# Kernel tuning notes

Hardware: AMD Instinct MI355X
Metric: run time of the kernel (lower is better)

## Reference

```python
"""Hybrid parallel-head-group backbone for a diffusion / flow-matching generator.

Each of DEPTH layers: adaLN-modulated RMSNorm -> one combined input projection whose
columns are partitioned among three token mixers running side by side on the same
normalised input (differential attention | chunked spatial-gating MLP | multi-scale
pooling), outputs concatenated over head groups -> one output projection -> gated residual;
then adaLN-modulated RMSNorm -> squared-ReLU MLP -> gated residual. Context tokens form an
un-noised prefix sharing all layer weights, modulated by c_ctx, reading only context.

Inputs: x (BATCH, SEQ, D_MODEL), c (BATCH, D_MODEL), ctx (BATCH, CTX_LEN, D_MODEL),
c_ctx (D_MODEL,), per-layer parameters stacked on a leading DEPTH axis.
Output: latent stream (BATCH, SEQ, D_MODEL).
"""
import math
import jax, jax.numpy as jnp
from jax import lax
import numpy as np


D_MODEL = 1024
BATCH = 8
SEQ = 4096
DEPTH = 4

CTX_LEN = 256
GRID_W = 64
EPS = 1e-6

DA_HEADS = 4
DA_WIDTH = D_MODEL // 2
DA_HEAD_DIM = DA_WIDTH // (2 * DA_HEADS)
ROPE_BASE = 10000.0
Q_BLOCK = 128

CM_GROUPS = 4
CM_WIDTH = D_MODEL // 4
CM_GROUP_DIM = CM_WIDTH // CM_GROUPS
CHUNK = 128

POOL_WINDOWS = (2, 4, 8, 16)
PL_WIDTH = D_MODEL // 4
PL_GROUP_DIM = PL_WIDTH // len(POOL_WINDOWS)

MIX_WIDTH = DA_WIDTH + CM_WIDTH + PL_WIDTH
IN_WIDTH = 3 * DA_WIDTH + 2 * CM_WIDTH + PL_WIDTH
D_FF = 4 * D_MODEL


def rmsnorm(x, g):
    xf = x.astype(jnp.float32)
    y = xf * lax.rsqrt(jnp.mean(xf * xf, axis=-1, keepdims=True) + EPS)
    return (y * g.astype(jnp.float32)).astype(x.dtype)


def modulation(cond, w_ada, b_ada):
    m = jax.nn.silu(cond) @ w_ada + b_ada
    return jnp.split(m, 6, axis=-1)


def modulate(h, shift, scale):
    return h * (1 + scale) + shift


def axial_rope_tables(n_tokens):
    n_rows = n_tokens // GRID_W
    row = jnp.repeat(jnp.arange(n_rows), GRID_W).astype(jnp.float32)
    col = jnp.tile(jnp.arange(GRID_W), n_rows).astype(jnp.float32)
    n_freq = DA_HEAD_DIM // 4
    inv = ROPE_BASE ** (-jnp.arange(n_freq, dtype=jnp.float32) / n_freq)
    ang = jnp.stack([row[:, None] * inv, col[:, None] * inv], axis=1)
    return jnp.cos(ang), jnp.sin(ang)


def apply_axial_rope(x, cos, sin):
    n_freq = x.shape[-1] // 4
    xs = x.astype(jnp.float32).reshape(x.shape[:-1] + (2, 2, n_freq))
    x1 = xs[..., 0, :]
    x2 = xs[..., 1, :]
    c = cos[None, :, None, None]
    s = sin[None, :, None, None]
    out = jnp.stack([x1 * c - x2 * s, x2 * c + x1 * s], axis=-2)
    return out.reshape(x.shape).astype(x.dtype)


def diff_attention(q, k, v, lam):
    scale = DA_HEAD_DIM ** -0.5
    s = jnp.einsum('bqhjd,bkhjd->bhjqk', q, k).astype(jnp.float32) * scale
    p = jax.nn.softmax(s, axis=-1)
    a = p[:, :, 0] - lam * p[:, :, 1]
    return jnp.einsum('bhqk,bkhe->bqhe', a.astype(v.dtype), v)


def latent_diff_attention(ql, kl, vl, kc, vc, lam):
    b, t, h, _, d = ql.shape
    k = jnp.concatenate([kc, kl], axis=1)
    v = jnp.concatenate([vc, vl], axis=1)
    nb = t // Q_BLOCK
    qb = jnp.moveaxis(ql.reshape(b, nb, Q_BLOCK, h, 2, d), 1, 0)
    out = lax.map(lambda qblk: diff_attention(qblk, k, v, lam), qb)
    return jnp.moveaxis(out, 0, 1).reshape(b, t, h, 2 * d)


def chunk_spatial_gating(u, v, g_v, w_s, b_s):
    b, t, _ = v.shape
    n = t // CHUNK
    vn = rmsnorm(v.reshape(b, t, CM_GROUPS, CM_GROUP_DIM), g_v.reshape(CM_GROUPS, CM_GROUP_DIM))
    vn = vn.reshape(b, n, CHUNK, CM_GROUPS, CM_GROUP_DIM)
    vm = jnp.einsum('gpq,bnqgc->bnpgc', w_s, vn) + b_s.T[:, :, None]
    return u * vm.reshape(b, t, CM_WIDTH)


def multiscale_pool(x, w_pool, s_pool):
    b, t, _ = x.shape
    xg = x.reshape(b, t, len(POOL_WINDOWS), PL_GROUP_DIM)
    pos = jnp.arange(t)
    outs = []
    for gi, w in enumerate(POOL_WINDOWS):
        xs = xg[:, :, gi].astype(jnp.float32)
        cs = jnp.concatenate([jnp.zeros_like(xs[:, :1]), jnp.cumsum(xs, axis=1)], axis=1)
        lo = jnp.clip(pos - w // 2, 0, t)
        hi = jnp.clip(pos + (w - w // 2), 0, t)
        mean = (cs[:, hi] - cs[:, lo]) / (hi - lo).astype(jnp.float32)[None, :, None]
        outs.append(mean - xs)
    d = jnp.stack(outs, axis=2).astype(x.dtype)
    y = jnp.einsum('btgc,gce->btge', d, w_pool).reshape(b, t, PL_WIDTH)
    return y * s_pool


def split_projection(h, w_in):
    z = h @ w_in
    b, t, _ = z.shape
    cuts = np.cumsum([DA_WIDTH, DA_WIDTH, DA_WIDTH, CM_WIDTH, CM_WIDTH])
    q, k, v, u, gv, p = jnp.split(z, [int(i) for i in cuts], axis=-1)
    q = q.reshape(b, t, DA_HEADS, 2, DA_HEAD_DIM)
    k = k.reshape(b, t, DA_HEADS, 2, DA_HEAD_DIM)
    v = v.reshape(b, t, DA_HEADS, 2 * DA_HEAD_DIM)
    return q, k, v, u, gv, p


def merge_heads(a, g_sub, lam_init, u, gv, p, g_v, w_s, b_s, w_pool, s_pool, w_out):
    b, t = a.shape[:2]
    a = (rmsnorm(a, g_sub) * (1 - lam_init)).reshape(b, t, DA_WIDTH)
    m_b = chunk_spatial_gating(u, gv, g_v, w_s, b_s)
    m_c = multiscale_pool(p, w_pool, s_pool)
    return jnp.concatenate([a, m_b, m_c], axis=-1) @ w_out


def sq_relu_mlp(h, w1, w2):
    return jnp.square(jax.nn.relu(h @ w1)) @ w2


def setup_inputs(seed: int = 0) -> dict:
    key = jax.random.key(seed)
    ks = jax.random.split(key, 24)
    f32 = jnp.float32
    nrm = lambda k, shape: jax.random.normal(k, shape, f32)
    L = DEPTH
    return {
        'x': nrm(ks[0], (BATCH, SEQ, D_MODEL)),
        'c': nrm(ks[1], (BATCH, D_MODEL)),
        'ctx': nrm(ks[2], (BATCH, CTX_LEN, D_MODEL)),
        'c_ctx': nrm(ks[3], (D_MODEL,)),
        'w_ada': nrm(ks[4], (L, D_MODEL, 6 * D_MODEL)) * (0.5 * D_MODEL ** -0.5),
        'b_ada': nrm(ks[5], (L, 6 * D_MODEL)) * 0.02,
        'g_norm_mix': 1.0 + 0.02 * nrm(ks[6], (L, D_MODEL)),
        'g_norm_mlp': 1.0 + 0.02 * nrm(ks[7], (L, D_MODEL)),
        'w_in': nrm(ks[8], (L, D_MODEL, IN_WIDTH)) * D_MODEL ** -0.5,
        'lam_q1': 0.1 * nrm(ks[9], (L, DA_HEAD_DIM)),
        'lam_k1': 0.1 * nrm(ks[10], (L, DA_HEAD_DIM)),
        'lam_q2': 0.1 * nrm(ks[11], (L, DA_HEAD_DIM)),
        'lam_k2': 0.1 * nrm(ks[12], (L, DA_HEAD_DIM)),
        'g_subln': 1.0 + 0.02 * nrm(ks[13], (L, 2 * DA_HEAD_DIM)),
        'g_vnorm': 1.0 + 0.02 * nrm(ks[14], (L, CM_WIDTH)),
        'w_spatial': nrm(ks[15], (L, CM_GROUPS, CHUNK, CHUNK)) * CHUNK ** -0.5,
        'b_spatial': 1.0 + 0.02 * nrm(ks[16], (L, CM_GROUPS, CHUNK)),
        'w_pool': nrm(ks[17], (L, len(POOL_WINDOWS), PL_GROUP_DIM, PL_GROUP_DIM)) * PL_GROUP_DIM ** -0.5,
        's_pool': 1.0 + 0.02 * nrm(ks[18], (L, PL_WIDTH)),
        'w_out': nrm(ks[19], (L, MIX_WIDTH, D_MODEL)) * MIX_WIDTH ** -0.5,
        'w1': nrm(ks[20], (L, D_MODEL, D_FF)) * D_MODEL ** -0.5,
        'w2': nrm(ks[21], (L, D_FF, D_MODEL)) * D_FF ** -0.5,
        'g_final': 1.0 + 0.02 * nrm(ks[22], (D_MODEL,)),
    }


def reference(x, c, ctx, c_ctx, w_ada, b_ada, g_norm_mix, g_norm_mlp, w_in,
              lam_q1, lam_k1, lam_q2, lam_k2, g_subln, g_vnorm, w_spatial, b_spatial,
              w_pool, s_pool, w_out, w1, w2, g_final):
    xl = x
    xc = ctx
    cos, sin = axial_rope_tables(xl.shape[1])
    for l in range(DEPTH):
        last = l == DEPTH - 1
        lam_init = 0.8 - 0.6 * math.exp(-0.3 * l)
        lam = (jnp.exp(jnp.sum(lam_q1[l].astype(jnp.float32) * lam_k1[l].astype(jnp.float32)))
               - jnp.exp(jnp.sum(lam_q2[l].astype(jnp.float32) * lam_k2[l].astype(jnp.float32)))
               + lam_init)
        sh1, sc1, gt1, sh2, sc2, gt2 = [m[:, None, :] for m in modulation(c, w_ada[l], b_ada[l])]
        csh1, csc1, cgt1, csh2, csc2, cgt2 = modulation(c_ctx, w_ada[l], b_ada[l])

        hl = modulate(rmsnorm(xl, g_norm_mix[l]), sh1, sc1)
        hc = modulate(rmsnorm(xc, g_norm_mix[l]), csh1, csc1)
        ql, kl, vl, ul, gvl, pl = split_projection(hl, w_in[l])
        qc, kc, vc, uc, gvc, pc = split_projection(hc, w_in[l])
        ql = apply_axial_rope(ql, cos, sin)
        kl = apply_axial_rope(kl, cos, sin)
        al = latent_diff_attention(ql, kl, vl, kc, vc, lam)
        mix_l = merge_heads(al, g_subln[l], lam_init, ul, gvl, pl, g_vnorm[l], w_spatial[l],
                            b_spatial[l], w_pool[l], s_pool[l], w_out[l])
        xl = xl + gt1 * mix_l
        if not last:
            ac = diff_attention(qc, kc, vc, lam)
            mix_c = merge_heads(ac, g_subln[l], lam_init, uc, gvc, pc, g_vnorm[l], w_spatial[l],
                                b_spatial[l], w_pool[l], s_pool[l], w_out[l])
            xc = xc + cgt1 * mix_c

        hl = modulate(rmsnorm(xl, g_norm_mlp[l]), sh2, sc2)
        xl = xl + gt2 * sq_relu_mlp(hl, w1[l], w2[l])
        if not last:
            hc = modulate(rmsnorm(xc, g_norm_mlp[l]), csh2, csc2)
            xc = xc + cgt2 * sq_relu_mlp(hc, w1[l], w2[l])
    return rmsnorm(xl, g_final)
```

## Files before the change

### kernel.hip

```cpp
#include <hip/hip_runtime.h>
#include <hip/hip_cooperative_groups.h>
#include <cstdio>
#include <cstdint>
namespace cg = cooperative_groups;
__device__ __forceinline__ int opaque_tid() { int t = threadIdx.x; asm volatile("" : "+v"(t)); return t; }
namespace pg8 {
#define PG8_LAS __attribute__((address_space(3)))
typedef unsigned short bf16_t;
typedef short bf16x8 __attribute__((ext_vector_type(8)));
typedef float f32x4 __attribute__((ext_vector_type(4)));
typedef unsigned u32x4 __attribute__((ext_vector_type(4)));
constexpr int BM = 256, BK = 64, HALF = 128, HTB = HALF * BK * 2  , STAGE_BYTES = 8 * HTB, NXCD = 8, WGM = 8;

__host__ __device__ __forceinline__ int lds_byte(int r, int c) { const int st = (r >> 4) * 2 + (c >> 5), rr = r & 15, cc = c & 31, ob = rr * 64 + cc * 2; return st * 1024 + (ob ^ (((ob >> 9) & 1) << 5)); }
__host__ __device__ __forceinline__ void stage_rc(int b, int& R, int& C) { const int st = b / 1024, sb = b % 1024, swz = sb ^ (((sb >> 9) & 1) << 5); R = (st >> 1) * 16 + swz / 64; C = (st & 1) * 32 + (swz % 64) / 2; }
__host__ __device__ __forceinline__ int perm32(int rho) { const int n = rho >> 4, i = rho & 15; return 8 * (i >> 2) + 4 * n + (i & 3); }

struct Unit { int pm, pn; };
struct Gemm { const bf16_t* A; const bf16_t* Bt; int M, N, K, ld; };

struct StaticOrder {
    int nM, nN, nwg, G, c;
    __host__ __device__ void init(int M, int N, int G_, int c_) { nM = M / BM; nN = N / BM; nwg = nM * nN; G = G_; c = c_; }
    __host__ __device__ bool next(int i, Unit& u) const {
// ... 240 lines not shown
        for (int ai = 0; ai < 2; ++ai)
#pragma unroll
            for (int m = 0; m < 4; ++m) {
                const int row = row0 + ai * 128 + m * 16;
                float rstd;
                { const f32x4* sp = (const f32x4*)(ssq + (size_t)row * 16); const f32x4 a = sp[0] + sp[1] + sp[2] + sp[3]; rstd = rsqrtf(((a[0] + a[1]) + (a[2] + a[3])) * (1.f / DM) + EPS); }
                f32x4 cs = {1.f, 1.f, 1.f, 1.f}, sn = {0.f, 0.f, 0.f, 0.f};
                if (rope) { const int pos = (wc & 1) ? (row & 63) : ((row >> 6) & 63); cs = *(const f32x4*)(cosT + pos * 16 + 4 * fq); sn = *(const f32x4*)(sinT + pos * 16 + 4 * fq); }
                bf16* rowp = Z + (size_t)row * INW + col0;
#pragma unroll
                for (int bj = 0; bj < 2; ++bj) {
                    const f32x4 x1 = acc[ai][bj][m][0] * rstd + bv[bj][0], x2 = acc[ai][bj][m][1] * rstd + bv[bj][1];
                    const f32x4 o1 = (x1 * cs - x2 * sn) * sc, o2 = (x2 * cs + x1 * sn) * sc;
                    *(u32x4*)(rowp + bj * 128) = (u32x4){cvtpk(o1[0], o1[1]), cvtpk(o1[2], o1[3]), cvtpk(o2[0], o2[1]), cvtpk(o2[2], o2[3])};
                }
            }
    }
};
struct EpiSqRelu {
    static constexpr bool PERM = true, AFTER_DRAIN = false;
    bf16* O; int ldc; const float* ssq; const float* bias;
    __device__ __forceinline__ void operator()(const pg8::f32x4 (&acc)[2][2][4][2], const pg8::Unit& u, int wr, int wc, int fr, int fq) const {
        const int row0 = u.pm * 256 + wr * 64 + fr, col0 = u.pn * 256 + wc * 32 + 8 * fq;
        const float* bp = bias + (size_t)((u.pm < ML / 256) ? (u.pm >> 4) : 8) * DFF + col0;
        f32x4 bv[2][2];
#pragma unroll
        for (int bj = 0; bj < 2; ++bj)
#pragma unroll
            for (int n = 0; n < 2; ++n) bv[bj][n] = *(const f32x4*)(bp + bj * 128 + n * 4);
#pragma unroll
        for (int ai = 0; ai < 2; ++ai)
#pragma unroll
            for (int m = 0; m < 4; ++m) { const int row = row0 + ai * 128 + m * 16; bf16* rowp = O + (size_t)row * ldc + col0;
                float rstd;
                { const f32x4* sp = (const f32x4*)(ssq + (size_t)row * 16); const f32x4 a = sp[0] + sp[1] + sp[2] + sp[3]; rstd = rsqrtf(((a[0] + a[1]) + (a[2] + a[3])) * (1.f / DM) + EPS); }
#pragma unroll
                for (int bj = 0; bj < 2; ++bj) {
                    f32x4 v0 = acc[ai][bj][m][0] * rstd + bv[bj][0], v1 = acc[ai][bj][m][1] * rstd + bv[bj][1];
#pragma unroll
                    for (int e = 0; e < 4; ++e) { const float a = fmaxf(v0[e], 0.f), b = fmaxf(v1[e], 0.f); v0[e] = a * a; v1[e] = b * b; }
                    u32x4 w; w.x = cvtpk(v0[0], v0[1]); w.y = cvtpk(v0[2], v0[3]); w.z = cvtpk(v1[0], v1[1]); w.w = cvtpk(v1[2], v1[3]);
                    *(u32x4*)(rowp + bj * 128) = w; } }
    }
};
#ifndef EPIRES_FENCE
#define EPIRES_FENCE
#endif
struct EpiRes {
    static constexpr bool PERM = true, AFTER_DRAIN = false;
    const void* srcL; _Float16* dstL; const void* srcC; _Float16* dstC; int src_f32; const float* gate;
    const float* nxt_g; const float* nxt_sc; bf16* XG; float* ssq;
    __device__ __forceinline__ void operator()(const pg8::f32x4 (&acc)[2][2][4][2], const pg8::Unit& u, int wr, int wc, int fr, int fq) const {
        const bool lat = u.pm < ML / 256;
        const int bidx = lat ? (u.pm >> 4) : 8;
        const float* g = gate + (size_t)bidx * 6144;
        const size_t rbase = lat ? 0 : (size_t)ML * DM;
        const float* src32 = (const float*)(lat ? srcL : srcC) - rbase; const _Float16* src16 = (const _Float16*)(lat ? srcL : srcC) - rbase;
        _Float16* dst = (lat ? dstL : dstC) - rbase;
        const int row0 = u.pm * 256 + wr * 64 + fr, col0 = u.pn * 256 + wc * 32 + 8 * fq;
        const bool has_next = nxt_g != nullptr;
        float ss[2][4];
#pragma unroll
        for (int ai = 0; ai < 2; ++ai)
#pragma unroll
            for (int m = 0; m < 4; ++m) ss[ai][m] = 0.f;
#pragma unroll
        for (int bj = 0; bj < 2; ++bj) { const int col = col0 + bj * 128;
            const f32x4 gv0 = *(const f32x4*)(g + col), gv1 = *(const f32x4*)(g + col + 4);
            f32x4 gm0 = {0.f, 0.f, 0.f, 0.f}, gm1 = {0.f, 0.f, 0.f, 0.f};
            if (has_next) { const float* sc = nxt_sc + (size_t)bidx * 6144 + col;
                gm0 = *(const f32x4*)(nxt_g + col) * (*(const f32x4*)sc + 1.f); gm1 = *(const f32x4*)(nxt_g + col + 4) * (*(const f32x4*)(sc + 4) + 1.f); }
#pragma unroll
            for (int ai = 0; ai < 2; ++ai)
#pragma unroll
                for (int m = 0; m < 4; ++m) { const size_t off = (size_t)(row0 + ai * 128 + m * 16) * DM + col;
                    f32x4 x0, x1;
                    if (src_f32) { x0 = *(const f32x4*)(src32 + off); x1 = *(const f32x4*)(src32 + off + 4); }
                    else { const u32x4 raw = *(const u32x4*)(src16 + off); const u32x2 lo = {raw[0], raw[1]}, hi2 = {raw[2], raw[3]};
                        x0 = __builtin_convertvector(__builtin_bit_cast(h16x4, lo), f32x4); x1 = __builtin_convertvector(__builtin_bit_cast(h16x4, hi2), f32x4); }
                    const f32x4 n0 = x0 + gv0 * acc[ai][bj][m][0], n1 = x1 + gv1 * acc[ai][bj][m][1];
                    { const u32x2 lo = __builtin_bit_cast(u32x2, __builtin_convertvector(n0, h16x4)), hi2 = __builtin_bit_cast(u32x2, __builtin_convertvector(n1, h16x4));
                      *(u32x4*)(dst + off) = (u32x4){lo[0], lo[1], hi2[0], hi2[1]}; }
                    if (has_next) { ss[ai][m] += ((n0[0] * n0[0] + n0[1] * n0[1]) + (n0[2] * n0[2] + n0[3] * n0[3])) + ((n1[0] * n1[0] + n1[1] * n1[1]) + (n1[2] * n1[2] + n1[3] * n1[3]));
                        const f32x4 y0 = n0 * gm0, y1 = n1 * gm1;
                        *(u32x4*)(XG + off) = (u32x4){cvtpk(y0[0], y0[1]), cvtpk(y0[2], y0[3]), cvtpk(y1[0], y1[1]), cvtpk(y1[2], y1[3])}; } }
        }
        if (has_next) {
#pragma unroll
            for (int ai = 0; ai < 2; ++ai)
#pragma unroll
                for (int m = 0; m < 4; ++m) { float v = ss[ai][m]; v += __shfl_xor(v, 16); v += __shfl_xor(v, 32);
                    if (fq == 0) ssq[(size_t)(row0 + ai * 128 + m * 16) * 16 + u.pn * 4 + wc] = v; }
        }
    }
};

struct EpiPartial {
    static constexpr bool PERM = false, AFTER_DRAIN = false;
    float* PART;
    __device__ __forceinline__ void operator()(const pg8::f32x4 (&acc)[2][2][4][2], const pg8::Unit& u, int wr, int wc, int fr, int fq) const {
        const int row0 = u.pm * 256 + wr * 64 + fr, col0 = u.pn * 256 + wc * 32 + 4 * fq;
#pragma unroll
        for (int ai = 0; ai < 2; ++ai)
#pragma unroll
            for (int m = 0; m < 4; ++m)
#pragma unroll
                for (int bj = 0; bj < 2; ++bj)
#pragma unroll
                    for (int n = 0; n < 2; ++n) *(f32x4*)(PART + (size_t)(row0 + ai * 128 + m * 16) * DM + col0 + bj * 128 + n * 16) = acc[ai][bj][m][n];
    }
};
struct OneUnit {
    pg8::Unit u0;
    __device__ __forceinline__ bool next(int i, pg8::Unit& u) const { if (i) return false; u = u0; return true; }
    __device__ __forceinline__ void a_ready(const pg8::Unit&) const {}
    __device__ __forceinline__ void done(const pg8::Unit&) const {}
};
__device__ __forceinline__ void ctx_finalize_phase(_Float16* XC, const float* PART, const float* gate8, const float* nxt_g, const float* nxt_sc8, bf16* H, float* ssq, int lane, int wave) {
    const int gw = blockIdx.x * 8 + wave, NGW = gridDim.x * 8;
    for (int row = gw; row < MC; row += NGW) {
        h16x4* xr = (h16x4*)(XC + (size_t)row * DM) + lane;
        f32x4 v[4]; float s = 0.f;
#pragma unroll
        for (int j = 0; j < 4; ++j) {
            f32x4 a = {0.f, 0.f, 0.f, 0.f};
#pragma unroll
            for (int ks = 0; ks < 8; ++ks) a += *((const f32x4*)(PART + ((size_t)ks * MC + row) * DM) + lane + 64 * j);
            v[j] = __builtin_convertvector(xr[64 * j], f32x4) + *((const f32x4*)gate8 + lane + 64 * j) * a; xr[64 * j] = __builtin_convertvector(v[j], h16x4);
            s += (v[j][0] * v[j][0] + v[j][1] * v[j][1]) + (v[j][2] * v[j][2] + v[j][3] * v[j][3]); }
        const float tot = wave_sum(s);
        u32x2* o = (u32x2*)(H + (size_t)(ML + row) * DM) + lane;
#pragma unroll
        for (int j = 0; j < 4; ++j) { const f32x4 y = v[j] * *((const f32x4*)nxt_g + lane + 64 * j) * (*((const f32x4*)nxt_sc8 + lane + 64 * j) + 1.f);
            u32x2 w; w.x = cvtpk(y[0], y[1]); w.y = cvtpk(y[2], y[3]); o[64 * j] = w; }
        if (lane < 16) ssq[(size_t)(ML + row) * 16 + lane] = (lane == 0) ? tot : 0.f;
    }
}

__device__ __forceinline__ void transpose_item(const float* W, int K, int N, bf16* WT, LAS float* scr, int item, int lane, int perm_lim = 0) {
    const int nblk = N / 32, kb = item / nblk, nb = item % nblk, k0 = 64 * kb, n0 = 32 * nb;
#pragma unroll 8
    for (int i = 0; i < 32; ++i) { const int kk = 2 * i + (lane >> 5); scr[kk * 33 + (lane & 31)] = W[(size_t)(k0 + kk) * N + n0 + (lane & 31)]; }
    asm volatile("s_waitcnt lgkmcnt(0)" ::: "memory");
    const int c = lane & 7;
#pragma unroll
    for (int j = 0; j < 4; ++j) { const int n = (lane >> 3) + 8 * j; const LAS float* s = scr + (8 * c) * 33 + n;
        u32x4 o; o.x = cvtpk(s[0 * 33], s[1 * 33]); o.y = cvtpk(s[2 * 33], s[3 * 33]); o.z = cvtpk(s[4 * 33], s[5 * 33]); o.w = cvtpk(s[6 * 33], s[7 * 33]);
        const int nn = (n0 < perm_lim) ? rope_perm32(n) : n;
        *(u32x4*)(WT + (size_t)(n0 + nn) * K + k0 + 8 * c) = o; }
    asm volatile("s_waitcnt lgkmcnt(0)" ::: "memory");
}

__device__ __forceinline__ void gemv9_item(const float* Wc, int ldw, const LAS float* vec, LAS float* red, float* outc, int ldo, const float* addb, int tid, int lane, int wave, bool perm = false);
__device__ __forceinline__ void prologue(const Params& P, LAS unsigned char* lds, int tid, int lane, int wave) {
    unsigned char* ws = P.ws;
    const int G = gridDim.x, gw = blockIdx.x * 8 + wave, NGW = G * 8;
    {
        LAS float* scr = (LAS float*)(lds + wave * 16384);
        constexpr int I_IN = (DM / 64) * (INW / 32), I_OUT = (DM / 64) * (DM / 32), I_1 = (DM / 64) * (DFF / 32), I_2 = (DFF / 64) * (DM / 32), I_P = 2;
        constexpr int PER_L = I_IN + I_OUT + I_1 + I_2 + 4 * I_P;
        for (int it = gw; it < DEPTH * PER_L; it += NGW) {
            const int l = it / PER_L; int r = it % PER_L;
            if (r < I_IN) { transpose_item(P.w_in + (size_t)l * DM * INW, DM, INW, (bf16*)(ws + OFF_WIN) + (size_t)l * INW * DM, scr, r, lane, 1024); continue; } r -= I_IN;
            if (r < I_OUT) { transpose_item(P.w_out + (size_t)l * DM * DM, DM, DM, (bf16*)(ws + OFF_WOUT) + (size_t)l * DM * DM, scr, r, lane); continue; } r -= I_OUT;
            if (r < I_1) { transpose_item(P.w1 + (size_t)l * DM * DFF, DM, DFF, (bf16*)(ws + OFF_W1) + (size_t)l * DFF * DM, scr, r, lane); continue; } r -= I_1;
            if (r < I_2) { transpose_item(P.w2 + (size_t)l * DFF * DM, DFF, DM, (bf16*)(ws + OFF_W2) + (size_t)l * DM * DFF, scr, r, lane); continue; } r -= I_2;
            const int g = r / I_P; r %= I_P;
            transpose_item(P.w_pool + (size_t)(l * 4 + g) * 4096, 64, 64, (bf16*)(ws + OFF_WPT) + (size_t)(l * 4 + g) * 4096, scr, r, lane);
        }
    }
    {
        bf16* wsp = (bf16*)(ws + OFF_WSP);
        for (int i = blockIdx.x * NTHR + tid; i < DEPTH * 4 * 128 * 128 / 4; i += G * NTHR) {
            const f32x4 v = *(const f32x4*)(P.w_sp + (size_t)i * 4); u32x2 o; o.x = cvtpk(v[0], v[1]); o.y = cvtpk(v[2], v[3]); *(u32x2*)(wsp + (size_t)i * 4) = o; }
    }
    if (blockIdx.x == (unsigned)(G - 1)) {
        float* cosT = (float*)(ws + OFF_TAB); float* sinT = cosT + 1024; float* lam = cosT + 2048;
        for (int idx = tid; idx < 1024; idx += NTHR) {
            const int pos = idx >> 4, i = idx & 15;
            const float inv = __builtin_amdgcn_exp2f(-(float)i * (13.287712379549449f / 16.0f));
            const double rev0 = (double)pos * (double)inv * 0.15915494309189535; const float rev = (float)(rev0 - floor(rev0));
            cosT[idx] = __builtin_amdgcn_cosf(rev); sinT[idx] = __builtin_amdgcn_sinf(rev);
        }
        if (tid < DEPTH) {
            const int l = tid; float s1 = 0.f, s2 = 0.f;
            for (int i = 0; i < 64; ++i) { s1 += P.lq1[l * 64 + i] * P.lk1[l * 64 + i]; s2 += P.lq2[l * 64 + i] * P.lk2[l * 64 + i]; }
            const float lam_init = 0.8f - 0.6f * expf(-0.3f * (float)l);
            lam[l] = expf(s1) - expf(s2) + lam_init;
        }
    }
    __syncthreads();
    {
        LAS float* vec = (LAS float*)lds; LAS float* red = (LAS float*)(lds + 1024 * 12 * 4);
        for (int i = tid; i < 9 * 1024; i += NTHR) { const int j = i >> 10, k = i & 1023; const float v = (j < 8) ? P.c[j * 1024 + k] : P.c_ctx[k]; vec[k * 12 + j] = v / (1.f + __expf(-v)); }
        __syncthreads();
        float* mod = (float*)(ws + OFF_MOD);
        for (int it = blockIdx.x; it < DEPTH * 96; it += G) {
            const int l = it / 96, n0 = (it % 96) * 64;
            gemv9_item(P.w_ada + (size_t)l * DM * 6144 + n0, 6144, vec, red, mod + (size_t)l * 9 * 6144 + n0, 6144, P.b_ada + l * 6144 + n0, tid, lane, wave);
        }
    }
}

__device__ __forceinline__ void gemv9_item(const float* Wc  , int ldw, const LAS float* vec, LAS float* red, float* outc  , int ldo, const float* addb  , int tid, int lane, int wave, bool perm) {
    float a[9];
#pragma unroll
    for (int j = 0; j < 9; ++j) a[j] = 0.f;
    const int k0 = wave * 128; const float* W = Wc + lane;
#pragma unroll 16
    for (int k = 0; k < 128; ++k) { const float w = W[(size_t)(k0 + k) * ldw];
        const LAS f32x4* vp = (const LAS f32x4*)(vec + (k0 + k) * 12); const f32x4 v0 = vp[0], v1 = vp[1], v2 = vp[2];
        a[0] += v0[0] * w; a[1] += v0[1] * w; a[2] += v0[2] * w; a[3] += v0[3] * w; a[4] += v1[0] * w; a[5] += v1[1] * w; a[6] += v1[2] * w; a[7] += v1[3] * w; a[8] += v2[0] * w; }
#pragma unroll
    for (int j = 0; j < 9; ++j) red[(wave * 9 + j) * 64 + lane] = a[j];
    __syncthreads();
    for (int idx = tid; idx < 576; idx += NTHR) { const int j = idx >> 6, ln = idx & 63; float sacc = 0.f;
#pragma unroll
        for (int w = 0; w < 8; ++w) sacc += red[(w * 9 + j) * 64 + ln];
        const int lo_ = perm ? ((ln & 32) + rope_perm32(ln & 31)) : ln;
        outc[(size_t)j * ldo + lo_] = sacc + (addb ? addb[ln] : 0.f); }
    __syncthreads();
}
__device__ __forceinline__ void prep_phase(const Params& P, LAS unsigned char* lds, int tid, int lane, int wave) {
    unsigned char* ws = P.ws;
    const float* mod = (const float*)(ws + OFF_MOD);
    LAS float* vec = (LAS float*)lds; LAS float* red = (LAS float*)(lds + 1024 * 12 * 4);
    for (int it = blockIdx.x; it < DEPTH * 100; it += gridDim.x) {
        const int l = it / 100, r = it % 100; const bool isin = r < 36; const int cb = isin ? r : r - 36;
        const float* sh = mod + (size_t)l * 9 * 6144 + (isin ? 0 : 3) * 1024;
        for (int i = tid; i < 9 * 1024; i += NTHR) { const int j = i >> 10, k = i & 1023; vec[k * 12 + j] = sh[(size_t)j * 6144 + k]; }
        __syncthreads();
        if (isin) gemv9_item(P.w_in + (size_t)l * DM * INW + cb * 64, INW, vec, red, (float*)(ws + OFF_BIN) + (size_t)l * 9 * INW + cb * 64, INW, nullptr, tid, lane, wave, cb * 64 < 1024);
        else gemv9_item(P.w1 + (size_t)l * DM * DFF + cb * 64, DFF, vec, red, (float*)(ws + OFF_B1) + (size_t)l * 9 * DFF + cb * 64, DFF, nullptr, tid, lane, wave);
    }
    const int gw = blockIdx.x * 8 + wave, NGW = gridDim.x * 8;
    bf16* H = (bf16*)(ws + OFF_H); float* ssq = (float*)(ws + OFF_SSQ);
    f32x4 gv[4];
#pragma unroll
    for (int j = 0; j < 4; ++j) gv[j] = *((const f32x4*)P.g_mix + lane + 64 * j);
    for (int row = gw; row < MT; row += NGW) {
        const float* xr = row < ML ? P.x + (size_t)row * DM : P.ctx + (size_t)(row - ML) * DM;
        const int bidx = row < ML ? (row >> 12) : 8;
        const float* sc = mod + (size_t)bidx * 6144 + 1024;
        f32x4 v[4]; float s = 0.f;
#pragma unroll
        for (int j = 0; j < 4; ++j) { v[j] = *((const f32x4*)xr + lane + 64 * j); s += (v[j][0] * v[j][0] + v[j][1] * v[j][1]) + (v[j][2] * v[j][2] + v[j][3] * v[j][3]); }
        const float tot = wave_sum(s);
        u32x2* o = (u32x2*)(H + (size_t)row * DM) + lane;
#pragma unroll
        for (int j = 0; j < 4; ++j) { const f32x4 scv = *((const f32x4*)sc + lane + 64 * j);
            const f32x4 y = v[j] * gv[j] * (scv + 1.f); u32x2 w; w.x = cvtpk(y[0], y[1]); w.y = cvtpk(y[2], y[3]); o[64 * j] = w; }
        if (lane < 16) ssq[(size_t)row * 16 + lane] = (lane == 0) ? tot : 0.f;
    }
}
__device__ __forceinline__ void final_norm_phase(const _Float16* xl, float* out, const float* g, int lane, int wave) {
    const int gw = blockIdx.x * 8 + wave, NGW = gridDim.x * 8;
    f32x4 gv[4];
#pragma unroll
    for (int j = 0; j < 4; ++j) gv[j] = *((const f32x4*)g + lane + 64 * j);
    for (int row = gw; row < ML; row += NGW) {
        const h16x4* xr = (const h16x4*)(xl + (size_t)row * DM) + lane; f32x4* orow = (f32x4*)(out + (size_t)row * DM) + lane;
        f32x4 v[4]; float s = 0.f;
#pragma unroll
        for (int j = 0; j < 4; ++j) { v[j] = __builtin_convertvector(xr[64 * j], f32x4); s += (v[j][0] * v[j][0] + v[j][1] * v[j][1]) + (v[j][2] * v[j][2] + v[j][3] * v[j][3]); }
        const float rstd = rsqrtf(wave_sum(s) * (1.f / DM) + EPS);
#pragma unroll
        for (int j = 0; j < 4; ++j) orow[64 * j] = v[j] * rstd * gv[j];
    }
}

constexpr int AT_KV = 0;
constexpr int AT_WS = 65536;
constexpr int AT_EX = 67584;
constexpr float THR = 8.f;

__device__ __forceinline__ void glds16(const void* gsrc, unsigned lds_dst) { unsigned keep;
    asm volatile("s_mov_b32 %0, m0\n\ts_mov_b32 m0, %2\n\ts_nop 0\n\tglobal_load_lds_dwordx4 %1, off\n\ts_mov_b32 m0, %0" : "=&s"(keep) : "v"(gsrc), "s"(lds_dst) : "memory"); }
__device__ __forceinline__ s16x4 vtr(const LAS unsigned char* p) { return __builtin_bit_cast(s16x4, __builtin_amdgcn_ds_read_tr16_b64_v4i16((LAS s16x4*)p)); }

__device__ __forceinline__ void attn_unit(const bf16* Z, bf16* MIX, int qrow0, int h, int ka, int nta, int kb, int ntb, float lam, float post, const float* gsub, LAS unsigned char* lds, int tid, int lane, int wave) {
    const int r32 = lane & 31, hi = lane >> 5, comp = wave >> 2, rg = wave & 3;
    const int NT = nta + ntb;
    const unsigned lds0 = (unsigned)(size_t)lds;
    unsigned ksrc[2], vsrc[2], kdst[2], vdst[2];
#pragma unroll
    for (int u = 0; u < 2; ++u) { const int bk = wave + 8 * u;
        { const int cmp = bk >> 3, j = bk & 7, kl = lane >> 3, c = (lane & 7) ^ kl; ksrc[u] = (unsigned)((8 * j + kl) * INW + 512 + h * 128 + cmp * 64 + c * 8); kdst[u] = (unsigned)(cmp * 8192 + j * 1024); }
        { const int db = bk >> 2, p = bk & 3, kl = lane >> 2, ch = lane & 3; vsrc[u] = (unsigned)((16 * p + kl) * INW + 1024 + h * 128 + db * 32 + ch * 8); vdst[u] = (unsigned)(32768 + db * 4096 + p * 1024); } }
#define AT_ROW(t) (((t) < nta) ? ka + 64 * (t) : kb + 64 * ((t) - nta))
#define AT_DMAK(t, buf) do { const bf16* rb_ = Z + (size_t)AT_ROW(t) * INW; _Pragma("unroll") for (int u = 0; u < 2; ++u) glds16(rb_ + ksrc[u], (unsigned)__builtin_amdgcn_readfirstlane(lds0 + (buf) * 16384 + kdst[u])); } while (0)
#define AT_DMAV(t, buf) do { const bf16* rb_ = Z + (size_t)AT_ROW(t) * INW; _Pragma("unroll") for (int u = 0; u < 2; ++u) glds16(rb_ + vsrc[u], (unsigned)__builtin_amdgcn_readfirstlane(lds0 + (buf) * 16384 + vdst[u])); } while (0)
#define AT_WAITBAR() do { asm volatile("s_waitcnt vmcnt(0)" ::: "memory"); __syncthreads(); } while (0)
    AT_DMAK(0, 0); AT_DMAK(1, 1); AT_DMAV(0, 0);
    bf16x8 qr[4];
    { const bf16* qp = Z + (size_t)(qrow0 + rg * 32 + r32) * INW + h * 128 + comp * 64 + hi * 8;
#pragma unroll
      for (int d0 = 0; d0 < 4; ++d0) qr[d0] = *(const bf16x8*)(qp + d0 * 16); }
    AT_WAITBAR();
    LAS float* wsf = (LAS float*)(lds + AT_WS) + wave * 64;
    f32x16 o[4];
#pragma unroll
    for (int d = 0; d < 4; ++d) o[d] = f32x16{};
    f32x16 negm = f32x16{};
    float mhat = 0.f, lsum = 0.f;
    const int koff = comp * 8192 + r32 * 128;
    const int voff = 32768 + ((lane >> 4) & 1) * 32 + (lane & 3) * 8 + (4 * hi + ((lane & 15) >> 2)) * 64;
    f32x16 C0, C1, P0, P1;
#define AT_ROWMAX(rm) do { float a_ = fmaxf(fmaxf(C0[0], C0[1]), C1[0]), b_ = fmaxf(fmaxf(C0[2], C0[3]), C1[1]); a_ = fmaxf(fmaxf(a_, C1[2]), C1[3]); \
        _Pragma("unroll") for (int r = 4; r < 16; r += 4) { a_ = fmaxf(fmaxf(a_, C0[r]), C0[r + 1]); b_ = fmaxf(fmaxf(b_, C0[r + 2]), C0[r + 3]); a_ = fmaxf(fmaxf(a_, C1[r]), C1[r + 1]); b_ = fmaxf(fmaxf(b_, C1[r + 2]), C1[r + 3]); } \
        rm = fmaxf(a_, b_); rm = fmaxf(rm, __shfl_xor(rm, 32)); } while (0)
    {
        const LAS unsigned char* kb_ = lds;
        C0 = negm; C1 = negm;
#pragma unroll
        for (int d0 = 0; d0 < 4; ++d0) { const int sw = (((2 * d0 + hi) ^ (r32 & 7)) << 4);
            C0 = __builtin_amdgcn_mfma_f32_32x32x16_bf16(*(const LAS bf16x8*)(kb_ + koff + sw), qr[d0], C0, 0, 0, 0);
            C1 = __builtin_amdgcn_mfma_f32_32x32x16_bf16(*(const LAS bf16x8*)(kb_ + koff + 32 * 128 + sw), qr[d0], C1, 0, 0, 0); }
        float rm; AT_ROWMAX(rm);
        mhat = rm;
#pragma unroll
        for (int r = 0; r < 16; ++r) { P0[r] = __builtin_amdgcn_exp2f(C0[r] - rm); P1[r] = __builtin_amdgcn_exp2f(C1[r] - rm); negm[r] = -mhat; }
    }
    __syncthreads();
    if (wave >= 4) __builtin_amdgcn_s_setprio(1);
    for (int t = 1; t < NT; ++t) {
        const LAS unsigned char* kb_ = lds + (t & 1) * 16384;
        const LAS unsigned char* vb_ = lds + ((t - 1) & 1) * 16384 + voff;
        if (t + 1 < NT) AT_DMAK(t + 1, (t + 1) & 1);
        AT_DMAV(t, t & 1);
        u32x4 pw[4]; float sacc = 0.f;
        C0 = negm; C1 = negm;
#pragma unroll
        for (int d0 = 0; d0 < 4; ++d0) { const int sw = (((2 * d0 + hi) ^ (r32 & 7)) << 4);
            C0 = __builtin_amdgcn_mfma_f32_32x32x16_bf16(*(const LAS bf16x8*)(kb_ + koff + sw), qr[d0], C0, 0, 0, 0);
            sacc += (P0[4 * d0] + P0[4 * d0 + 1]) + (P0[4 * d0 + 2] + P0[4 * d0 + 3]);
            pw[d0 >> 1][(d0 & 1) * 2] = cvtpk(P0[4 * d0], P0[4 * d0 + 1]); pw[d0 >> 1][(d0 & 1) * 2 + 1] = cvtpk(P0[4 * d0 + 2], P0[4 * d0 + 3]);
            C1 = __builtin_amdgcn_mfma_f32_32x32x16_bf16(*(const LAS bf16x8*)(kb_ + koff + 32 * 128 + sw), qr[d0], C1, 0, 0, 0);
            sacc += (P1[4 * d0] + P1[4 * d0 + 1]) + (P1[4 * d0 + 2] + P1[4 * d0 + 3]);
            pw[2 + (d0 >> 1)][(d0 & 1) * 2] = cvtpk(P1[4 * d0], P1[4 * d0 + 1]); pw[2 + (d0 >> 1)][(d0 & 1) * 2 + 1] = cvtpk(P1[4 * d0 + 2], P1[4 * d0 + 3]); }
        lsum += sacc;
        __builtin_amdgcn_sched_group_barrier(0x008, 2, 1);
#pragma unroll
        for (int i_ = 0; i_ < 6; ++i_) { __builtin_amdgcn_sched_group_barrier(0x400, 5, 1); __builtin_amdgcn_sched_group_barrier(0x008, 1, 1); }
        __builtin_amdgcn_sched_group_barrier(0x400, 2, 1);
        float rm; AT_ROWMAX(rm);
        bool resc = false;
        if (__any(rm > THR)) {
            const float dl = fmaxf(rm, 0.f);
            mhat += dl;
#pragma unroll
            for (int r = 0; r < 16; ++r) { C0[r] -= dl; C1[r] -= dl; negm[r] = -mhat; }
            const float f = __builtin_amdgcn_exp2f(-dl);
            lsum *= f;
            if (hi == 0) wsf[r32] = f;
            resc = true;
        }
#pragma unroll
        for (int d0 = 0; d0 < 4; ++d0)
#pragma unroll
            for (int ks = 0; ks < 4; ++ks) {
                const s16x4 lo = vtr(vb_ + d0 * 4096 + ks * 1024), hh = vtr(vb_ + d0 * 4096 + ks * 1024 + 512);
                const bf16x8 vf = (bf16x8){lo[0], lo[1], lo[2], lo[3], hh[0], hh[1], hh[2], hh[3]};
                o[d0] = __builtin_amdgcn_mfma_f32_32x32x16_bf16(__builtin_bit_cast(bf16x8, pw[ks]), vf, o[d0], 0, 0, 0);
                const int e = (d0 * 4 + ks);
                if (e < 8) { P0[2 * e] = __builtin_amdgcn_exp2f(C0[2 * e]); P0[2 * e + 1] = __builtin_amdgcn_exp2f(C0[2 * e + 1]); }
                else { P1[2 * e - 16] = __builtin_amdgcn_exp2f(C1[2 * e - 16]); P1[2 * e - 15] = __builtin_amdgcn_exp2f(C1[2 * e - 15]); }
            }
        if (resc) {
#pragma unroll
            for (int r = 0; r < 16; ++r) { const float fr_ = wsf[crow(r, hi)];
#pragma unroll
                for (int d = 0; d < 4; ++d) o[d][r] *= fr_; }
        }
        AT_WAITBAR();
    }
    __builtin_amdgcn_s_setprio(0);
    {
        const LAS unsigned char* vb_ = lds + ((NT - 1) & 1) * 16384 + voff;
        float sacc = 0.f;
#pragma unroll
        for (int r = 0; r < 16; ++r) sacc += P0[r] + P1[r];
        lsum += sacc;
        u32x4 pw[4];
        pw[0] = (u32x4){cvtpk(P0[0], P0[1]), cvtpk(P0[2], P0[3]), cvtpk(P0[4], P0[5]), cvtpk(P0[6], P0[7])};
        pw[1] = (u32x4){cvtpk(P0[8], P0[9]), cvtpk(P0[10], P0[11]), cvtpk(P0[12], P0[13]), cvtpk(P0[14], P0[15])};
        pw[2] = (u32x4){cvtpk(P1[0], P1[1]), cvtpk(P1[2], P1[3]), cvtpk(P1[4], P1[5]), cvtpk(P1[6], P1[7])};
        pw[3] = (u32x4){cvtpk(P1[8], P1[9]), cvtpk(P1[10], P1[11]), cvtpk(P1[12], P1[13]), cvtpk(P1[14], P1[15])};
// ... 210 lines not shown
        for (int r = 0; r < 16; ++r) op[(rb * 32 + crow(r, hi)) * 72 + e] = f2bf(acc[r] * sp);
    }
    __syncthreads();
    {
        bf16* mrow = MIX + (size_t)(tok0 + q) * DM + g * 64 + cq * 16;
        *(u32x4*)(mrow + 512) = *(const LAS u32x4*)(og + q * 72 + cq * 16); *(u32x4*)(mrow + 512 + 8) = *(const LAS u32x4*)(og + q * 72 + cq * 16 + 8);
        *(u32x4*)(mrow + 768) = *(const LAS u32x4*)(op + q * 72 + cq * 16); *(u32x4*)(mrow + 768 + 8) = *(const LAS u32x4*)(op + q * 72 + cq * 16 + 8);
    }
}

#define XB_TMO      128
#define XB_XCNT(j)  (256  + 64 * (j))
#define XB_XSUB(j)  (1280 + 64 * (j))
#define XB_XGEN(j)  (2304 + 64 * (j))
#define XB_TOP      3328
#define XB_TOPGEN   3392
#define XCD_BAR_WORDS 3456
#define XB_SPIN_CAP (1u << 18)

__device__ __forceinline__ unsigned xb_ld(unsigned* p)              { return __hip_atomic_load(p, __ATOMIC_RELAXED, __HIP_MEMORY_SCOPE_AGENT); }
__device__ __forceinline__ unsigned xb_add(unsigned* p, unsigned v) { return __hip_atomic_fetch_add(p, v, __ATOMIC_RELAXED, __HIP_MEMORY_SCOPE_AGENT); }
__device__ __forceinline__ unsigned xb_xcc_id() { return (unsigned)__builtin_amdgcn_s_getreg((3 << 11) | 20) & 0xFu; }
#define XB_SPIN(cond, bar) do { unsigned _sp = 0; while (cond) { __builtin_amdgcn_s_sleep(1); \
    if ((++_sp & 255u) == 0u) { if (xb_ld(&(bar)[XB_TMO])) break; if (_sp > XB_SPIN_CAP) { atomicAdd(&(bar)[XB_TMO], 1u); break; } } } } while (0)

struct XcdBarrier {
    unsigned* bar; unsigned x;
    volatile LAS unsigned* st;
};

__device__ __forceinline__ XcdBarrier xcd_barrier_post(unsigned* bar, volatile LAS unsigned* st) {
    XcdBarrier b; b.bar = bar; b.x = xb_xcc_id(); b.st = st;
    if (threadIdx.x == 0) (void)xb_add(&bar[XB_XCNT(b.x)], 1u);
    return b;
}
__device__ __forceinline__ void xcd_barrier_complete(unsigned* bar, unsigned x, unsigned& nloc, unsigned& nx) {
    const unsigned G = gridDim.x * gridDim.y * gridDim.z;
    unsigned sum, cnt, mine, sp = 0u;
    for (;;) {
        sum = 0u; cnt = 0u; mine = 0u;
#pragma unroll
        for (unsigned j = 0; j < 16; ++j) { const unsigned c = xb_ld(&bar[XB_XCNT(j)]); sum += c; cnt += (c > 0u) ? 1u : 0u; mine = (j == x) ? c : mine; }
        if (sum == G) break;
        __builtin_amdgcn_s_sleep(1);
        if ((++sp & 255u) == 0u) { if (xb_ld(&bar[XB_TMO])) break; if (sp > XB_SPIN_CAP) { atomicAdd(&bar[XB_TMO], 1u); break; } }
    }
    nloc = mine > 0u ? mine : 1u; nx = cnt > 0u ? cnt : 1u;
}

__device__ __forceinline__ void xcd_barrier(const XcdBarrier& b) {
    asm volatile("s_waitcnt vmcnt(0)" ::: "memory");
    __syncthreads();
    if (threadIdx.x == 0) {
        unsigned* bar = b.bar;
        __builtin_amdgcn_s_waitcnt(0);
        unsigned nloc = b.st[0], nx = b.st[1];
        if (nloc == 0u) { xcd_barrier_complete(bar, b.x, nloc, nx); b.st[0] = nloc; b.st[1] = nx; }
        const unsigned old = xb_add(&bar[XB_XSUB(b.x)], 1u);
        const unsigned gen = old / nloc;
        if (old + 1u == (gen + 1u) * nloc) {
            __builtin_amdgcn_fence(__ATOMIC_RELEASE, "agent");
            asm volatile("s_waitcnt vmcnt(0)" ::: "memory");
            const unsigned og = xb_add(&bar[XB_TOP], 1u);
            const unsigned tg = og / nx;
            if (og + 1u == (tg + 1u) * nx) xb_add(&bar[XB_TOPGEN], 1u);
            else XB_SPIN(xb_ld(&bar[XB_TOPGEN]) == tg, bar);
            __builtin_amdgcn_fence(__ATOMIC_ACQUIRE, "agent");
            xb_add(&bar[XB_XGEN(b.x)], 1u);
            asm volatile("s_waitcnt vmcnt(0)" ::: "memory");
        } else {
            XB_SPIN(xb_ld(&bar[XB_XGEN(b.x)]) == gen, bar);
            __builtin_amdgcn_fence(__ATOMIC_ACQUIRE, "agent");
            asm volatile("s_waitcnt vmcnt(0)" ::: "memory");
        }
    }
    __syncthreads();
}

__global__ void __launch_bounds__(NTHR, 2) fwd_megakernel(Params P) {
    extern __shared__ __attribute__((aligned(16))) unsigned char lds_raw[];
    LAS unsigned char* lds = (LAS unsigned char*)lds_raw;
    cg::grid_group grid = cg::this_grid();
    const int G = gridDim.x, bid = blockIdx.x;
#define TLW const int tid = opaque_tid(), lane = tid & 63, wave = __builtin_amdgcn_readfirstlane(tid >> 6); (void)tid; (void)lane; (void)wave
    unsigned char* ws = P.ws;
    float* mod = (float*)(ws + OFF_MOD);
    const float* cosT = (const float*)(ws + OFF_TAB); const float* sinT = cosT + 1024; const float* lamv = cosT + 2048;
    bf16* H = (bf16*)(ws + OFF_H); bf16* Z = (bf16*)(ws + OFF_Z); bf16* MIX = (bf16*)(ws + OFF_MIX); bf16* HID = (bf16*)(ws + OFF_HID);
    _Float16* XC = (_Float16*)(ws + OFF_XC); _Float16* XL = (_Float16*)(ws + OFF_XL);

    {   TLW;
        if (bid == 0) for (int i = tid; i < XCD_BAR_WORDS; i += NTHR) ((unsigned*)(ws + OFF_BAR))[i] = 0u;
        if (tid < 16) ((LAS unsigned*)(lds + LDS_BYTES - 64))[tid] = 0u;
        __syncthreads();
    }
#ifndef NO_PRO
    { TLW; prologue(P, lds, tid, lane, wave); }
#endif
    grid.sync();
    const XcdBarrier xbar = xcd_barrier_post((unsigned*)(ws + OFF_BAR), (volatile LAS unsigned*)(lds + LDS_BYTES - 64));
#define GRID_BAR() xcd_barrier(xbar)
    float* SSQ = (float*)(ws + OFF_SSQ);
    { TLW; prep_phase(P, lds, tid, lane, wave); }
    GRID_BAR();

    for (int l = 0; l < DEPTH; ++l) {
        const bool last = (l == DEPTH - 1);
        const void* xl_src = (l == 0) ? (const void*)P.x : (const void*)XL;
        const void* xc_src = (l == 0) ? (const void*)P.ctx : (const void*)XC;
        const float* mod_l = mod + (size_t)l * 9 * 6144;
        {
            pg8::Gemm g{H, (const bf16*)(ws + OFF_WIN) + (size_t)l * INW * DM, MT, INW, DM, DM}; pg8::StaticOrder S; S.init(MT, INW, G, bid);
            EpiInProj E{Z, cosT, sinT, SSQ, (const float*)(ws + OFF_BIN) + (size_t)l * 9 * INW};
#ifndef NO_G1
            pg8::gemm_phase<EpiInProj, pg8::StaticOrder, true, true>(lds, g, S, E);
#endif
        }
        GRID_BAR();
        {
            TLW;
            const float lam = lamv[l];
            const float lam_init = 0.8f - 0.6f * expf(-0.3f * (float)l);
            const float post = 1.f - lam_init;
            const float* gsub = P.g_sub + l * 128;
            const int n_lat = NB * 4 * (SEQ / 128);
            const int n_ctx = last ? 0 : NB * 4 * (CTXL / 128);
#ifndef NO_ATTN
            const int vcu = (G % 8 == 0) ? (bid % 8) * (G / 8) + bid / 8 : bid;
            for (int u = vcu; u < n_lat + n_ctx; u += G) {
                if (u < n_lat) { const int b = u >> 7, h = (u >> 5) & 3, qb = u & 31;
                    attn_unit(Z, MIX, b * SEQ + qb * 128, h, ML + b * CTXL, CTXL / 64, b * SEQ, SEQ / 64, lam, post, gsub, lds, tid, lane, wave);
                } else { const int v = u - n_lat, b = v >> 3, h = (v >> 1) & 3, qb = v & 1;
                    attn_unit(Z, MIX, ML + b * CTXL + qb * 128, h, ML + b * CTXL, CTXL / 64, 0, 0, lam, post, gsub, lds, tid, lane, wave); }
            }
#endif
#ifndef NO_SMALL
            const int nblk = (last ? ML : MT) / 128;
            for (int it = bid; it < nblk * 4; it += G) {
                const int tb = it >> 2, g = it & 3;
                small_item(Z, MIX, tb * 128, g, (const bf16*)(ws + OFF_WSP) + (size_t)(l * 4 + g) * 16384, P.b_sp + (l * 4 + g) * 128, P.g_v + l * 256,
                           (const bf16*)(ws + OFF_WPT) + (size_t)(l * 4 + g) * 4096, P.s_pool + l * 256, lds, tid, lane, wave);
            }
#endif
        }
        GRID_BAR();
        const int Mrows = last ? ML : MT;
        {
            pg8::Gemm g{MIX, (const bf16*)(ws + OFF_WOUT) + (size_t)l * DM * DM, Mrows, DM, DM, DM}; pg8::StaticOrder S; S.init(Mrows, DM, G, bid);
            EpiRes E{xl_src, XL, xc_src, XC, (l == 0) ? 1 : 0, mod_l + 2 * 1024, P.g_mlp + l * DM, mod_l + 4 * 1024, H, SSQ};
#ifndef NO_G2
            pg8::gemm_phase<EpiRes, pg8::StaticOrder, true, true>(lds, g, S, E);
#endif
        }
        GRID_BAR();
        {
            pg8::Gemm g{H, (const bf16*)(ws + OFF_W1) + (size_t)l * DFF * DM, Mrows, DFF, DM, DM}; pg8::StaticOrder S; S.init(Mrows, DFF, G, bid);
            EpiSqRelu E{HID, DFF, SSQ, (const float*)(ws + OFF_B1) + (size_t)l * 9 * DFF};
#ifndef NO_G3
            pg8::gemm_phase<EpiSqRelu, pg8::StaticOrder, true, true>(lds, g, S, E);
#endif
        }
        GRID_BAR();
        {
            pg8::Gemm g{HID, (const bf16*)(ws + OFF_W2) + (size_t)l * DM * DFF, ML, DM, DFF, DFF}; pg8::StaticOrder S; S.init(ML, DM, G, bid);
            EpiRes E{XL, XL, XC, XC, 0, mod_l + 5 * 1024, last ? (const float*)nullptr : P.g_mix + (l + 1) * DM, mod_l + 9 * 6144 + 1 * 1024, H, SSQ};
#ifndef NO_G4
            pg8::gemm_phase<EpiRes, pg8::StaticOrder, true, true>(lds, g, S, E);
#endif
        }
        if (!last) {
            for (int su = bid; su < 256; su += G) {
                const int tile = su >> 3, ks = su & 7;
                pg8::Gemm g{HID + (size_t)ML * DFF + ks * 512, (const bf16*)(ws + OFF_W2) + (size_t)l * DM * DFF + ks * 512, MC, DM, 512, DFF};
                OneUnit S{{tile >> 2, tile & 3}};
                EpiPartial E{P.out + (size_t)ks * MC * DM};
                pg8::gemm_phase<EpiPartial, OneUnit, false, true>(lds, g, S, E);
            }
            GRID_BAR();
            { TLW; ctx_finalize_phase(XC, (const float*)P.out, mod_l + 8 * 6144 + 5 * 1024, P.g_mix + (l + 1) * DM, mod_l + 9 * 6144 + 8 * 6144 + 1 * 1024, H, SSQ, lane, wave); }
        }
        GRID_BAR();
    }
    { TLW; final_norm_phase(XL, P.out, P.g_final, lane, wave); }
}

extern "C" void kernel_launch(void* const* d_in, const int* in_sizes, int n_in, void* d_out, int out_size, void* d_ws, size_t ws_size, hipStream_t stream) {
    static int grid_blocks = 0;
    if (grid_blocks == 0) {
        if (n_in != 23 || ws_size < WS_NEED) { fprintf(stderr, "kernel_launch: unexpected n_in %d or ws_size %zu (need %zu)\n", n_in, ws_size, (size_t)WS_NEED); grid_blocks = -1; return; }
        int dev = 0, cus = 0, per_cu = 0;
        hipGetDevice(&dev);
        hipDeviceGetAttribute(&cus, hipDeviceAttributeMultiprocessorCount, dev);
        if (hipFuncSetAttribute((const void*)fwd_megakernel, hipFuncAttributeMaxDynamicSharedMemorySize, LDS_BYTES) != hipSuccess) { fprintf(stderr, "kernel_launch: hipFuncSetAttribute failed\n"); grid_blocks = -1; return; }
        hipOccupancyMaxActiveBlocksPerMultiprocessor(&per_cu, (const void*)fwd_megakernel, NTHR, LDS_BYTES);
        if (per_cu < 1) { fprintf(stderr, "kernel_launch: occupancy query says %d blocks per CU\n", per_cu); per_cu = 1; }
        (void)hipGetLastError();
        grid_blocks = cus * per_cu;
    }
    if (grid_blocks < 0) return;
    Params p{};
    const float** pp = (const float**)&p;
    for (int i = 0; i < 23; ++i) pp[i] = (const float*)d_in[i];
    p.out = (float*)d_out; p.ws = (unsigned char*)d_ws;
    void* args[] = {&p};
    hipError_t e = hipLaunchCooperativeKernel((const void*)fwd_megakernel, dim3(grid_blocks), dim3(NTHR), args, LDS_BYTES, stream);
    if (e != hipSuccess) fprintf(stderr, "cooperative launch failed: %s (grid %d)\n", hipGetErrorString(e), grid_blocks);
}
```

Baseline: 6.057 ms.

## Defer per-layer weight transposes into layer loop and widen gemv tiles

Weight transposes for layers after the first are moved out of the prologue and run per layer after the output-projection GEMM, so they can overlap with other work instead of serialising up front. When the grid has 256 blocks, the first 32 blocks skip the transposes. The gemv9 routine now processes 128 columns per item with float2 loads and batched 32-row weight prefetch, halving the item count for the modulation and bias gemvs. Bias gemv work is also regrouped per layer with a rotated starting block. The trade-off is extra work inside the timed layer loop, which may lengthen that phase and the grid barrier that follows it.

```diff
diff --git a/kernel.hip b/kernel.hip
--- a/kernel.hip
+++ b/kernel.hip
@@ -416,23 +416,25 @@
 }
 
 __device__ __forceinline__ void gemv9_item(const float* Wc, int ldw, const LAS float* vec, LAS float* red, float* outc, int ldo, const float* addb, int tid, int lane, int wave, bool perm = false);
+__device__ __forceinline__ void transposes_layer(const Params& P, int l, LAS unsigned char* lds, int gw, int NGW, int wave, int lane) {
+    unsigned char* ws = P.ws;
+    LAS float* scr = (LAS float*)(lds + wave * 16384);
+    constexpr int I_IN = (DM / 64) * (INW / 32), I_OUT = (DM / 64) * (DM / 32), I_1 = (DM / 64) * (DFF / 32), I_2 = (DFF / 64) * (DM / 32), I_P = 2;
+    constexpr int PER_L = I_IN + I_OUT + I_1 + I_2 + 4 * I_P;
+    for (int it = gw; it < PER_L; it += NGW) {
+        int r = it;
+        if (r < I_IN) { transpose_item(P.w_in + (size_t)l * DM * INW, DM, INW, (bf16*)(ws + OFF_WIN) + (size_t)l * INW * DM, scr, r, lane, 1024); continue; } r -= I_IN;
+        if (r < I_OUT) { transpose_item(P.w_out + (size_t)l * DM * DM, DM, DM, (bf16*)(ws + OFF_WOUT) + (size_t)l * DM * DM, scr, r, lane); continue; } r -= I_OUT;
+        if (r < I_1) { transpose_item(P.w1 + (size_t)l * DM * DFF, DM, DFF, (bf16*)(ws + OFF_W1) + (size_t)l * DFF * DM, scr, r, lane); continue; } r -= I_1;
+        if (r < I_2) { transpose_item(P.w2 + (size_t)l * DFF * DM, DFF, DM, (bf16*)(ws + OFF_W2) + (size_t)l * DM * DFF, scr, r, lane); continue; } r -= I_2;
+        const int g = r / I_P; r %= I_P;
+        transpose_item(P.w_pool + (size_t)(l * 4 + g) * 4096, 64, 64, (bf16*)(ws + OFF_WPT) + (size_t)(l * 4 + g) * 4096, scr, r, lane);
+    }
+}
 __device__ __forceinline__ void prologue(const Params& P, LAS unsigned char* lds, int tid, int lane, int wave) {
     unsigned char* ws = P.ws;
     const int G = gridDim.x, gw = blockIdx.x * 8 + wave, NGW = G * 8;
-    {
-        LAS float* scr = (LAS float*)(lds + wave * 16384);
-        constexpr int I_IN = (DM / 64) * (INW / 32), I_OUT = (DM / 64) * (DM / 32), I_1 = (DM / 64) * (DFF / 32), I_2 = (DFF / 64) * (DM / 32), I_P = 2;
-        constexpr int PER_L = I_IN + I_OUT + I_1 + I_2 + 4 * I_P;
-        for (int it = gw; it < DEPTH * PER_L; it += NGW) {
-            const int l = it / PER_L; int r = it % PER_L;
-            if (r < I_IN) { transpose_item(P.w_in + (size_t)l * DM * INW, DM, INW, (bf16*)(ws + OFF_WIN) + (size_t)l * INW * DM, scr, r, lane, 1024); continue; } r -= I_IN;
-            if (r < I_OUT) { transpose_item(P.w_out + (size_t)l * DM * DM, DM, DM, (bf16*)(ws + OFF_WOUT) + (size_t)l * DM * DM, scr, r, lane); continue; } r -= I_OUT;
-            if (r < I_1) { transpose_item(P.w1 + (size_t)l * DM * DFF, DM, DFF, (bf16*)(ws + OFF_W1) + (size_t)l * DFF * DM, scr, r, lane); continue; } r -= I_1;
-            if (r < I_2) { transpose_item(P.w2 + (size_t)l * DFF * DM, DFF, DM, (bf16*)(ws + OFF_W2) + (size_t)l * DM * DFF, scr, r, lane); continue; } r -= I_2;
-            const int g = r / I_P; r %= I_P;
-            transpose_item(P.w_pool + (size_t)(l * 4 + g) * 4096, 64, 64, (bf16*)(ws + OFF_WPT) + (size_t)(l * 4 + g) * 4096, scr, r, lane);
-        }
-    }
+    transposes_layer(P, 0, lds, gw, NGW, wave, lane);
     {
         bf16* wsp = (bf16*)(ws + OFF_WSP);
         for (int i = blockIdx.x * NTHR + tid; i < DEPTH * 4 * 128 * 128 / 4; i += G * NTHR) {
@@ -459,44 +461,57 @@
         for (int i = tid; i < 9 * 1024; i += NTHR) { const int j = i >> 10, k = i & 1023; const float v = (j < 8) ? P.c[j * 1024 + k] : P.c_ctx[k]; vec[k * 12 + j] = v / (1.f + __expf(-v)); }
         __syncthreads();
         float* mod = (float*)(ws + OFF_MOD);
-        for (int it = blockIdx.x; it < DEPTH * 96; it += G) {
-            const int l = it / 96, n0 = (it % 96) * 64;
+        for (int it = blockIdx.x; it < DEPTH * 48; it += G) {
+            const int l = it / 48, n0 = (it % 48) * 128;
             gemv9_item(P.w_ada + (size_t)l * DM * 6144 + n0, 6144, vec, red, mod + (size_t)l * 9 * 6144 + n0, 6144, P.b_ada + l * 6144 + n0, tid, lane, wave);
         }
     }
 }
 
 __device__ __forceinline__ void gemv9_item(const float* Wc  , int ldw, const LAS float* vec, LAS float* red, float* outc  , int ldo, const float* addb  , int tid, int lane, int wave, bool perm) {
-    float a[9];
-#pragma unroll
-    for (int j = 0; j < 9; ++j) a[j] = 0.f;
-    const int k0 = wave * 128; const float* W = Wc + lane;
-#pragma unroll 16
-    for (int k = 0; k < 128; ++k) { const float w = W[(size_t)(k0 + k) * ldw];
-        const LAS f32x4* vp = (const LAS f32x4*)(vec + (k0 + k) * 12); const f32x4 v0 = vp[0], v1 = vp[1], v2 = vp[2];
-        a[0] += v0[0] * w; a[1] += v0[1] * w; a[2] += v0[2] * w; a[3] += v0[3] * w; a[4] += v1[0] * w; a[5] += v1[1] * w; a[6] += v1[2] * w; a[7] += v1[3] * w; a[8] += v2[0] * w; }
-#pragma unroll
-    for (int j = 0; j < 9; ++j) red[(wave * 9 + j) * 64 + lane] = a[j];
-    __syncthreads();
-    for (int idx = tid; idx < 576; idx += NTHR) { const int j = idx >> 6, ln = idx & 63; float sacc = 0.f;
-#pragma unroll
-        for (int w = 0; w < 8; ++w) sacc += red[(w * 9 + j) * 64 + ln];
-        const int lo_ = perm ? ((ln & 32) + rope_perm32(ln & 31)) : ln;
+    f32x2_t a[9];
+#pragma unroll
+    for (int j = 0; j < 9; ++j) a[j] = (f32x2_t){0.f, 0.f};
+    const int k0 = wave * 128; const float* W = Wc + 2 * lane;
+#pragma unroll 1
+    for (int kb = 0; kb < 128; kb += 32) {
+        f32x2_t w[32];
+#pragma unroll
+        for (int i = 0; i < 32; ++i) w[i] = *(const f32x2_t*)(W + (size_t)(k0 + kb + i) * ldw);
+#pragma unroll
+        for (int i = 0; i < 32; ++i) {
+            if ((i & 3) == 0) asm volatile("" ::: "memory");
+            const LAS f32x4* vp = (const LAS f32x4*)(vec + (k0 + kb + i) * 12); const f32x4 v0 = vp[0], v1 = vp[1], v2 = vp[2];
+            a[0] += w[i] * v0[0]; a[1] += w[i] * v0[1]; a[2] += w[i] * v0[2]; a[3] += w[i] * v0[3]; a[4] += w[i] * v1[0]; a[5] += w[i] * v1[1]; a[6] += w[i] * v1[2]; a[7] += w[i] * v1[3]; a[8] += w[i] * v2[0]; }
+    }
+#pragma unroll
+    for (int j = 0; j < 9; ++j) *(LAS f32x2_t*)(red + (wave * 9 + j) * 128 + 2 * lane) = a[j];
+    __syncthreads();
+    for (int idx = tid; idx < 9 * 128; idx += NTHR) { const int j = idx >> 7, ln = idx & 127; float sacc = 0.f;
+#pragma unroll
+        for (int w_ = 0; w_ < 8; ++w_) sacc += red[(w_ * 9 + j) * 128 + ln];
+        const int lo_ = perm ? ((ln & 96) + rope_perm32(ln & 31)) : ln;
         outc[(size_t)j * ldo + lo_] = sacc + (addb ? addb[ln] : 0.f); }
     __syncthreads();
+}
+__device__ __forceinline__ void bias_layer(const Params& P, int l, LAS unsigned char* lds, int first, int stride, int tid, int lane, int wave) {
+    unsigned char* ws = P.ws;
+    const float* mod = (const float*)(ws + OFF_MOD);
+    LAS float* vec = (LAS float*)lds; LAS float* red = (LAS float*)(lds + 1024 * 12 * 4);
+    for (int r = first; r < 50; r += stride) {
+        const bool isin = r < 18; const int cb = isin ? r : r - 18;
+        const float* sh = mod + (size_t)l * 9 * 6144 + (isin ? 0 : 3) * 1024;
+        for (int i = tid; i < 9 * 1024; i += NTHR) { const int j = i >> 10, k = i & 1023; vec[k * 12 + j] = sh[(size_t)j * 6144 + k]; }
+        __syncthreads();
+        if (isin) gemv9_item(P.w_in + (size_t)l * DM * INW + cb * 128, INW, vec, red, (float*)(ws + OFF_BIN) + (size_t)l * 9 * INW + cb * 128, INW, nullptr, tid, lane, wave, cb * 128 < 1024);
+        else gemv9_item(P.w1 + (size_t)l * DM * DFF + cb * 128, DFF, vec, red, (float*)(ws + OFF_B1) + (size_t)l * 9 * DFF + cb * 128, DFF, nullptr, tid, lane, wave);
+    }
 }
 __device__ __forceinline__ void prep_phase(const Params& P, LAS unsigned char* lds, int tid, int lane, int wave) {
     unsigned char* ws = P.ws;
     const float* mod = (const float*)(ws + OFF_MOD);
     LAS float* vec = (LAS float*)lds; LAS float* red = (LAS float*)(lds + 1024 * 12 * 4);
-    for (int it = blockIdx.x; it < DEPTH * 100; it += gridDim.x) {
-        const int l = it / 100, r = it % 100; const bool isin = r < 36; const int cb = isin ? r : r - 36;
-        const float* sh = mod + (size_t)l * 9 * 6144 + (isin ? 0 : 3) * 1024;
-        for (int i = tid; i < 9 * 1024; i += NTHR) { const int j = i >> 10, k = i & 1023; vec[k * 12 + j] = sh[(size_t)j * 6144 + k]; }
-        __syncthreads();
-        if (isin) gemv9_item(P.w_in + (size_t)l * DM * INW + cb * 64, INW, vec, red, (float*)(ws + OFF_BIN) + (size_t)l * 9 * INW + cb * 64, INW, nullptr, tid, lane, wave, cb * 64 < 1024);
-        else gemv9_item(P.w1 + (size_t)l * DM * DFF + cb * 64, DFF, vec, red, (float*)(ws + OFF_B1) + (size_t)l * 9 * DFF + cb * 64, DFF, nullptr, tid, lane, wave);
-    }
+    for (int l = 0; l < DEPTH; ++l) bias_layer(P, l, lds, (blockIdx.x + 192 * l) % gridDim.x, gridDim.x, tid, lane, wave);
     const int gw = blockIdx.x * 8 + wave, NGW = gridDim.x * 8;
     bf16* H = (bf16*)(ws + OFF_H); float* ssq = (float*)(ws + OFF_SSQ);
     f32x4 gv[4];
@@ -1013,6 +1028,11 @@
             pg8::gemm_phase<EpiRes, pg8::StaticOrder, true, true>(lds, g, S, E);
 #endif
         }
+        if (!last) {
+            TLW; __syncthreads();
+            if (G == 256) { if (bid >= 32) transposes_layer(P, l + 1, lds, (bid - 32) * 8 + wave, 224 * 8, wave, lane); }
+            else transposes_layer(P, l + 1, lds, bid * 8 + wave, G * 8, wave, lane);
+        }
         GRID_BAR();
         {
             pg8::Gemm g{H, (const bf16*)(ws + OFF_W1) + (size_t)l * DFF * DM, Mrows, DFF, DM, DM}; pg8::StaticOrder S; S.init(Mrows, DFF, G, bid);
```

New measurement: 5.996 ms. Within noise of the previous version (-1.0%).
